# Performance work log

Hardware: AMD Instinct MI355X
Metric: run time of the kernel (lower is better)

## Reference

```python
import math
import jax, jax.numpy as jnp
from jax import lax

D_MODEL = 1024
BATCH = 8
SEQ = 4096
DEPTH = 2

CHUNK = 64
SSD_HEADS = 16
SSD_HEAD_DIM = 64
SSD_INNER = SSD_HEADS * SSD_HEAD_DIM
SSD_GROUPS = 2
SSD_STATE = 128
SSD_CONV = 4
SSD_CHUNK = CHUNK
SSD_CONV_DIM = SSD_INNER + 2 * SSD_GROUPS * SSD_STATE
SGU_BLOCK = 128
SGU_GROUPS = 8
SGU_WIDTH = 1024
SGU_GROUP_DIM = SGU_WIDTH // SGU_GROUPS
EVEN_IN = SSD_INNER + SSD_CONV_DIM + SSD_HEADS + 2 * SGU_WIDTH
EVEN_MIX = SSD_INNER + SGU_WIDTH
DIFF_HEADS = 8
DIFF_HEAD_DIM = 64
DIFF_V_DIM = 2 * DIFF_HEAD_DIM
DIFF_QK = DIFF_HEADS * 2 * DIFF_HEAD_DIM
Q_BLOCK = 128
D_FF = 4 * D_MODEL
DEEPNORM_ALPHA = (2 * DEPTH) ** 0.25
DEEPNORM_BETA = (8 * DEPTH) ** -0.25
N_EVEN = (DEPTH + 1) // 2
N_ODD = DEPTH // 2
LN_EPS = 1e-5


def layer_norm(x, g, b):
    xf = x.astype(jnp.float32)
    mu = jnp.mean(xf, axis=-1, keepdims=True)
    var = jnp.mean(jnp.square(xf - mu), axis=-1, keepdims=True)
    y = (xf - mu) * lax.rsqrt(var + LN_EPS) * g.astype(jnp.float32) + b.astype(jnp.float32)
    return y.astype(x.dtype)


def rms_norm(x, w):
    xf = x.astype(jnp.float32)
    y = xf * lax.rsqrt(jnp.mean(jnp.square(xf), axis=-1, keepdims=True) + LN_EPS)
    return (y * w.astype(jnp.float32)).astype(x.dtype)


def causal_dwconv(x, w, b):
    c = x.shape[-1]
    y = lax.conv_general_dilated(x, w[:, None, :].astype(x.dtype), window_strides=(1,),
                                 padding=[(SSD_CONV - 1, 0)],
                                 dimension_numbers=('NWC', 'WIO', 'NWC'),
                                 feature_group_count=c)
    return y + b.astype(x.dtype)


def ssd_chunked_scan(x, dt, a, bm, cm):
    bsz, s, h, p = x.shape
    L = SSD_CHUNK
    nc = s // L
    g = SSD_GROUPS
    hg = h // g
    n = bm.shape[-1]
    xdt = (x * dt[..., None]).reshape(bsz, nc, L, g, hg, p)
    da = (dt * a).reshape(bsz, nc, L, g, hg)
    bm = bm.reshape(bsz, nc, L, g, n)
    cm = cm.reshape(bsz, nc, L, g, n)
    a_cs = jnp.cumsum(da, axis=2)
    causal = jnp.tril(jnp.ones((L, L), dtype=bool))
    seg = a_cs[:, :, :, None] - a_cs[:, :, None, :]
    decay = jnp.exp(jnp.where(causal[None, None, :, :, None, None], seg, -jnp.inf))
    cb = jnp.einsum('bctgn,bcsgn->bctsg', cm, bm)
    y_diag = jnp.einsum('bctsgh,bcsghp->bctghp', cb[..., None] * decay, xdt)
    state_decay = jnp.exp(a_cs[:, :, -1:] - a_cs)
    chunk_states = jnp.einsum('bclgn,bclgh,bclghp->bcghpn', bm, state_decay, xdt)
    chunk_decay = jnp.exp(a_cs[:, :, -1])

    def step(state, inp):
        s_c, d_c = inp
        return d_c[..., None, None] * state + s_c, state

    h0 = jnp.zeros((bsz, g, hg, p, n), jnp.float32)
    _, prev = lax.scan(step, h0, (jnp.moveaxis(chunk_states, 1, 0), jnp.moveaxis(chunk_decay, 1, 0)))
    prev = jnp.moveaxis(prev, 0, 1)
    y_off = jnp.einsum('bctgn,bcghpn,bctgh->bctghp', cm, prev, jnp.exp(a_cs))
    return (y_diag + y_off).reshape(bsz, s, h, p)


def ssd_mixer(z, xbc, dt_raw, conv_w, conv_b, dt_bias, a_log, d_skip, norm_w):
    bsz, s, _ = z.shape
    f32 = jnp.float32
    xbc = jax.nn.silu(causal_dwconv(xbc, conv_w, conv_b))
    xs, bm, cm = jnp.split(xbc, [SSD_INNER, SSD_INNER + SSD_GROUPS * SSD_STATE], axis=-1)
    xs = xs.astype(f32).reshape(bsz, s, SSD_HEADS, SSD_HEAD_DIM)
    bm = bm.astype(f32).reshape(bsz, s, SSD_GROUPS, SSD_STATE)
    cm = cm.astype(f32).reshape(bsz, s, SSD_GROUPS, SSD_STATE)
    dt = jax.nn.softplus(dt_raw.astype(f32) + dt_bias.astype(f32))
    a = -jnp.exp(a_log.astype(f32))
    y = ssd_chunked_scan(xs, dt, a, bm, cm) + xs * d_skip.astype(f32)[:, None]
    y = y.reshape(bsz, s, SSD_INNER) * jax.nn.silu(z.astype(f32))
    yg = y.reshape(bsz, s, SSD_GROUPS, SSD_INNER // SSD_GROUPS)
    yg = yg * lax.rsqrt(jnp.mean(jnp.square(yg), axis=-1, keepdims=True) + LN_EPS)
    y = yg.reshape(bsz, s, SSD_INNER) * norm_w.astype(f32)
    return y.astype(z.dtype)


def sgu_mixer(proj, ln_g, ln_b, w_s, b_s):
    bsz, s, _ = proj.shape
    u, v = jnp.split(jax.nn.gelu(proj, approximate=False), 2, axis=-1)
    v = layer_norm(v, ln_g, ln_b)
    nb = s // SGU_BLOCK
    v = v.reshape(bsz, nb, SGU_BLOCK, SGU_GROUPS, SGU_GROUP_DIM)
    cpos = jnp.arange(SGU_BLOCK) // CHUNK
    mask = cpos[:, None] >= cpos[None, :]
    w = jnp.where(mask[None], w_s, jnp.zeros_like(w_s))
    mixed = jnp.einsum('gts,bnsgc->bntgc', w, v) + b_s.T[None, None, :, :, None]
    return u * mixed.reshape(bsz, s, SGU_WIDTH)


def alibi_slopes(n_heads):
    return jnp.exp2(-8.0 * jnp.arange(1, n_heads + 1, dtype=jnp.float32) / n_heads)


def diff_attention(x, w_qkv, lq1, lk1, lq2, lk2, subln_w, w_out, lambda_init):
    bsz, s, _ = x.shape
    f32 = jnp.float32
    qkv = x @ w_qkv
    q, k, v = jnp.split(qkv, [DIFF_QK, 2 * DIFF_QK], axis=-1)
    q = q.reshape(bsz, s, DIFF_HEADS, 2, DIFF_HEAD_DIM)
    k = k.reshape(bsz, s, DIFF_HEADS, 2, DIFF_HEAD_DIM)
    v = v.reshape(bsz, s, DIFF_HEADS, DIFF_V_DIM)
    lam = (jnp.exp(jnp.sum(lq1.astype(f32) * lk1.astype(f32)))
           - jnp.exp(jnp.sum(lq2.astype(f32) * lk2.astype(f32))) + lambda_init)
    slopes = alibi_slopes(DIFF_HEADS)
    nb = s // Q_BLOCK
    qb = jnp.moveaxis(q.reshape(bsz, nb, Q_BLOCK, DIFF_HEADS, 2, DIFF_HEAD_DIM), 1, 0)
    k_pos = jnp.arange(s)
    scale = DIFF_HEAD_DIM ** -0.5

    def block(args):
        q_i, i = args
        q_pos = i * Q_BLOCK + jnp.arange(Q_BLOCK)
        sc = jnp.einsum('bqhmd,bkhmd->bhmqk', q_i, k, preferred_element_type=f32) * scale
        dist = jnp.abs(q_pos[:, None] - k_pos[None, :]).astype(f32)
        allowed = (k_pos[None, :] // CHUNK) <= (q_pos[:, None] // CHUNK)
        bias = jnp.where(allowed[None], -slopes[:, None, None] * dist[None], -jnp.inf)
        pr = jax.nn.softmax(sc + bias[None, :, None], axis=-1)
        attn = pr[:, :, 0] - lam * pr[:, :, 1]
        return jnp.einsum('bhqk,bkhe->bqhe', attn.astype(v.dtype), v)

    o = lax.map(block, (qb, jnp.arange(nb)))
    o = jnp.moveaxis(o, 0, 1).reshape(bsz, s, DIFF_HEADS, DIFF_V_DIM)
    o = rms_norm(o, subln_w) * (1.0 - lambda_init)
    return o.reshape(bsz, s, DIFF_HEADS * DIFF_V_DIM) @ w_out


def setup_inputs(seed: int = 0) -> dict:
    key = jax.random.key(seed)
    ks = jax.random.split(key, 28)
    f32 = jnp.float32

    def nrm(k, shape, sd):
        return sd * jax.random.normal(k, shape, f32)

    x = jax.random.normal(ks[0], (BATCH, SEQ, D_MODEL), f32)
    even_w_in = nrm(ks[1], (N_EVEN, D_MODEL, EVEN_IN), D_MODEL ** -0.5)
    even_conv_w = nrm(ks[2], (N_EVEN, SSD_CONV, SSD_CONV_DIM), SSD_CONV ** -0.5)
    even_conv_b = nrm(ks[3], (N_EVEN, SSD_CONV_DIM), 0.01)
    dt0 = jnp.exp(jax.random.uniform(ks[4], (N_EVEN, SSD_HEADS), f32, math.log(1e-3), math.log(1e-1)))
    even_dt_bias = dt0 + jnp.log(-jnp.expm1(-dt0))
    even_a_log = jnp.log(jax.random.uniform(ks[5], (N_EVEN, SSD_HEADS), f32, 1.0, 16.0))
    even_d = 1.0 + nrm(ks[6], (N_EVEN, SSD_HEADS), 0.1)
    even_ssd_norm_w = 1.0 + nrm(ks[7], (N_EVEN, SSD_INNER), 0.02)
    even_sgu_ln_g = 1.0 + nrm(ks[8], (N_EVEN, SGU_WIDTH), 0.02)
    even_sgu_ln_b = nrm(ks[9], (N_EVEN, SGU_WIDTH), 0.02)
    even_sgu_w = nrm(ks[10], (N_EVEN, SGU_GROUPS, SGU_BLOCK, SGU_BLOCK), 0.5 * SGU_BLOCK ** -0.5)
    even_sgu_b = 1.0 + nrm(ks[11], (N_EVEN, SGU_GROUPS, SGU_BLOCK), 0.02)
    even_w_out = nrm(ks[12], (N_EVEN, EVEN_MIX, D_MODEL), EVEN_MIX ** -0.5 * DEEPNORM_BETA)
    w_qk = nrm(ks[13], (N_ODD, D_MODEL, 2 * DIFF_QK), D_MODEL ** -0.5)
    w_v = nrm(ks[14], (N_ODD, D_MODEL, DIFF_HEADS * DIFF_V_DIM), D_MODEL ** -0.5 * DEEPNORM_BETA)
    odd_w_qkv = jnp.concatenate([w_qk, w_v], axis=-1)
    odd_lambda_q1 = nrm(ks[15], (N_ODD, DIFF_HEAD_DIM), 0.1)
    odd_lambda_k1 = nrm(ks[16], (N_ODD, DIFF_HEAD_DIM), 0.1)
    odd_lambda_q2 = nrm(ks[17], (N_ODD, DIFF_HEAD_DIM), 0.1)
    odd_lambda_k2 = nrm(ks[18], (N_ODD, DIFF_HEAD_DIM), 0.1)
    odd_subln_w = 1.0 + nrm(ks[19], (N_ODD, DIFF_V_DIM), 0.02)
    odd_w_out = nrm(ks[20], (N_ODD, DIFF_HEADS * DIFF_V_DIM, D_MODEL),
                    (DIFF_HEADS * DIFF_V_DIM) ** -0.5 * DEEPNORM_BETA)
    ln_mix_g = 1.0 + nrm(ks[21], (DEPTH, D_MODEL), 0.02)
    ln_mix_b = nrm(ks[22], (DEPTH, D_MODEL), 0.02)
    ln_ffn_g = 1.0 + nrm(ks[23], (DEPTH, D_MODEL), 0.02)
    ln_ffn_b = nrm(ks[24], (DEPTH, D_MODEL), 0.02)
    mlp_w_up = nrm(ks[25], (DEPTH, D_MODEL, D_FF), D_MODEL ** -0.5 * DEEPNORM_BETA)
    mlp_w_down = nrm(ks[26], (DEPTH, D_FF, D_MODEL), D_FF ** -0.5 * DEEPNORM_BETA)
    return {'x': x, 'even_w_in': even_w_in, 'even_conv_w': even_conv_w, 'even_conv_b': even_conv_b,
            'even_dt_bias': even_dt_bias, 'even_a_log': even_a_log, 'even_d': even_d,
            'even_ssd_norm_w': even_ssd_norm_w, 'even_sgu_ln_g': even_sgu_ln_g,
            'even_sgu_ln_b': even_sgu_ln_b, 'even_sgu_w': even_sgu_w, 'even_sgu_b': even_sgu_b,
            'even_w_out': even_w_out, 'odd_w_qkv': odd_w_qkv, 'odd_lambda_q1': odd_lambda_q1,
            'odd_lambda_k1': odd_lambda_k1, 'odd_lambda_q2': odd_lambda_q2, 'odd_lambda_k2': odd_lambda_k2,
            'odd_subln_w': odd_subln_w, 'odd_w_out': odd_w_out, 'ln_mix_g': ln_mix_g, 'ln_mix_b': ln_mix_b,
            'ln_ffn_g': ln_ffn_g, 'ln_ffn_b': ln_ffn_b, 'mlp_w_up': mlp_w_up, 'mlp_w_down': mlp_w_down}


def reference(x, even_w_in, even_conv_w, even_conv_b, even_dt_bias, even_a_log, even_d,
              even_ssd_norm_w, even_sgu_ln_g, even_sgu_ln_b, even_sgu_w, even_sgu_b, even_w_out,
              odd_w_qkv, odd_lambda_q1, odd_lambda_k1, odd_lambda_q2, odd_lambda_k2, odd_subln_w,
              odd_w_out, ln_mix_g, ln_mix_b, ln_ffn_g, ln_ffn_b, mlp_w_up, mlp_w_down):
    h = x
    split_pts = [SSD_INNER, SSD_INNER + SSD_CONV_DIM, SSD_INNER + SSD_CONV_DIM + SSD_HEADS]
    for l in range(DEPTH):
        i = l // 2
        if l % 2 == 0:
            proj = h @ even_w_in[i]
            z, xbc, dt_raw, sgu_in = jnp.split(proj, split_pts, axis=-1)
# ... rest of the reference not shown
```

## Files before the change

kernel.hip:

```cpp
#include <hip/hip_runtime.h>
#include <hip/hip_cooperative_groups.h>
#include <cstdio>
#include <cstdint>
namespace cg = cooperative_groups;
#define LAS __attribute__((address_space(3)))
namespace pg8 {
#define PG8_LAS __attribute__((address_space(3)))
typedef unsigned short bf16_t;
typedef short bf16x8 __attribute__((ext_vector_type(8)));
typedef float f32x4 __attribute__((ext_vector_type(4)));
typedef unsigned u32x4 __attribute__((ext_vector_type(4)));
constexpr int BM = 256, BK = 64, HALF = 128, HTB = HALF * BK * 2  , STAGE_BYTES = 8 * HTB, NXCD = 8, WGM = 8;

__host__ __device__ __forceinline__ int lds_byte(int r, int c) { const int st = (r >> 4) * 2 + (c >> 5), rr = r & 15, cc = c & 31, ob = rr * 64 + cc * 2; return st * 1024 + (ob ^ (((ob >> 9) & 1) << 5)); }
__host__ __device__ __forceinline__ void stage_rc(int b, int& R, int& C) { const int st = b / 1024, sb = b % 1024, swz = sb ^ (((sb >> 9) & 1) << 5); R = (st >> 1) * 16 + swz / 64; C = (st & 1) * 32 + (swz % 64) / 2; }
__host__ __device__ __forceinline__ int perm32(int rho) { const int n = rho >> 4, i = rho & 15; return 8 * (i >> 2) + 4 * n + (i & 3); }

struct Unit { int pm, pn; };
struct Gemm { const bf16_t* A; const bf16_t* Bt; int M, N, K; };

struct StaticOrder {
    int nM, nN, nwg, G, c;
    __host__ __device__ void init(int M, int N, int G_, int c_) { nM = M / BM; nN = N / BM; nwg = nM * nN; G = G_; c = c_; }
    __host__ __device__ bool next(int i, Unit& u) const {
// ... 302 lines not shown
#define REP_ATTN 1
#endif
#ifndef REP_MIX
#define REP_MIX 1
#endif

constexpr size_t MiB = 1u << 20;
constexpr size_t WS_WIN = 1 * MiB, WS_WOUT0 = 11 * MiB, WS_WUP0 = 15 * MiB, WS_WDN0 = 23 * MiB, WS_WQK = 31 * MiB, WS_WV = 35 * MiB,
                 WS_WO1 = 37 * MiB, WS_WUP1 = 39 * MiB, WS_WDN1 = 47 * MiB, WS_SGUW = 55 * MiB;
constexpr size_t WS_XB = 64 * MiB;
constexpr size_t WS_BIG = 128 * MiB;
constexpr size_t WS_XBC = 384 * MiB;
constexpr size_t WS_DT = 480 * MiB;
constexpr size_t WS_END = 482 * MiB;

__device__ __forceinline__ unsigned pk2(float lo, float hi) { f32x2_t v = {lo, hi}; bf16x2_t b = __builtin_convertvector(v, bf16x2_t); return __builtin_bit_cast(unsigned, b); }
__device__ __forceinline__ float bflo(unsigned u) { return __uint_as_float(u << 16); }
__device__ __forceinline__ float bfhi(unsigned u) { return __uint_as_float(u & 0xffff0000u); }
__device__ __forceinline__ float bf2f(bf16_t h) { return __uint_as_float((unsigned)h << 16); }
__device__ __forceinline__ bf16_t f2bf(float f) { return (bf16_t)(pk2(f, 0.f) & 0xffffu); }
__device__ __forceinline__ float wave_sum(float v) {
#pragma unroll
    for (int o = 1; o < 64; o <<= 1) v += __shfl_xor(v, o);
    return v;
}
__device__ __forceinline__ float sigmoidf_(float x) { return 1.0f / (1.0f + __expf(-x)); }
#define MFMA16(a, b, c) __builtin_amdgcn_mfma_f32_16x16x32_bf16((a), (b), (c), 0, 0, 0)
#define MFMA32(a, b, c) __builtin_amdgcn_mfma_f32_32x32x16_bf16((a), (b), (c), 0, 0, 0)

__device__ __forceinline__ void tr_item(const float* W, int ld, int c0, bf16_t* WT, int K, int row0, float scale, LAS float* scr, int kb, int nb, int lane) {
    const int k0 = 64 * kb, n0 = 32 * nb;
#pragma unroll 8
    for (int i = 0; i < 32; ++i) { const int kk = 2 * i + (lane >> 5); scr[kk * 33 + (lane & 31)] = W[(size_t)(k0 + kk) * ld + c0 + n0 + (lane & 31)] * scale; }
    asm volatile("s_waitcnt lgkmcnt(0)" ::: "memory");
    const int c = lane & 7;
#pragma unroll
    for (int j = 0; j < 4; ++j) { const int n = (lane >> 3) + 8 * j; const LAS float* s = scr + (8 * c) * 33 + n;
        u32x4 o; o.x = pk2(s[0 * 33], s[1 * 33]); o.y = pk2(s[2 * 33], s[3 * 33]); o.z = pk2(s[4 * 33], s[5 * 33]); o.w = pk2(s[6 * 33], s[7 * 33]);
        *(u32x4*)(WT + (size_t)(row0 + n0 + n) * K + k0 + 8 * c) = o; }
    asm volatile("s_waitcnt lgkmcnt(0)" ::: "memory");
}
struct P0Args { const float *x, *w_in, *w_out0, *w_up, *w_dn, *w_qkv, *w_o1, *sgu_w; unsigned char* ws; };
__device__ __forceinline__ void p0_prologue(LAS unsigned char* lds, const P0Args& a, int G) {
    const int tid = threadIdx.x, lane = tid & 63, wid = __builtin_amdgcn_readfirstlane(tid >> 6);
    LAS float* scr = (LAS float*)(lds + wid * 16384);
    const int gw = blockIdx.x * NWAVES + wid, NGW = G * NWAVES;
    bf16_t* WIN = (bf16_t*)(a.ws + WS_WIN);
#define TR_MAT(src, ld, c0, ncols, dst, K, row0, scale) { const int nblk = (ncols) / 32, nit = ((K) / 64) * nblk; \
        if (r < nit) { tr_item((src), (ld), (c0), (dst), (K), (row0), (scale), scr, r / nblk, r % nblk, lane); continue; } r -= nit; }
    constexpr int NIT = 16 * 80 + 16 * 64 + 32 * 32 + 2 * (16 * 128) + 2 * (64 * 32) + 16 * 32 + 16 * 32 + 16 * 32 + 16 * 32;
    for (int it = gw; it < NIT; it += NGW) {
        int r = it;
        TR_MAT(a.w_in, 4624, 0, 2560, WIN, 1024, 0, 1.f)
        TR_MAT(a.w_in, 4624, 2576, 2048, WIN, 1024, 2560, 1.f)
        TR_MAT(a.w_out0, 1024, 0, 1024, (bf16_t*)(a.ws + WS_WOUT0), 2048, 0, 1.f)
        TR_MAT(a.w_up, 4096, 0, 4096, (bf16_t*)(a.ws + WS_WUP0), 1024, 0, 1.f)
        TR_MAT(a.w_up + (size_t)1024 * 4096, 4096, 0, 4096, (bf16_t*)(a.ws + WS_WUP1), 1024, 0, 1.f)
        TR_MAT(a.w_dn, 1024, 0, 1024, (bf16_t*)(a.ws + WS_WDN0), 4096, 0, 1.f)
        TR_MAT(a.w_dn + (size_t)4096 * 1024, 1024, 0, 1024, (bf16_t*)(a.ws + WS_WDN1), 4096, 0, 1.f)
        TR_MAT(a.w_qkv, 3072, 0, 1024, (bf16_t*)(a.ws + WS_WQK), 1024, 0, QSCALE)
        TR_MAT(a.w_qkv, 3072, 1024, 1024, (bf16_t*)(a.ws + WS_WQK), 1024, 1024, 1.f)
        TR_MAT(a.w_qkv, 3072, 2048, 1024, (bf16_t*)(a.ws + WS_WV), 1024, 0, 1.f)
        TR_MAT(a.w_o1, 1024, 0, 1024, (bf16_t*)(a.ws + WS_WO1), 1024, 0, 1.f)
    }
#undef TR_MAT
    const size_t gt = (size_t)blockIdx.x * NTHR + tid, NGT = (size_t)G * NTHR;
    for (size_t i = gt; i < (size_t)256 * 1024; i += NGT) { const int n = (int)(i >> 10), k = (int)(i & 1023);
        WIN[(size_t)(4608 + n) * 1024 + k] = n < 16 ? f2bf(a.w_in[(size_t)k * 4624 + 2560 + n]) : (bf16_t)0; }
    bf16_t* SW = (bf16_t*)(a.ws + WS_SGUW);
    for (size_t i = gt; i < (size_t)8 * 128 * 128; i += NGT) { const int s = (int)(i & 127), t = (int)((i >> 7) & 127);
        SW[i] = ((t >> 6) >= (s >> 6)) ? f2bf(a.sgu_w[i]) : (bf16_t)0; }
    bf16_t* XB = (bf16_t*)(a.ws + WS_XB);
    for (size_t i = gt; i < (size_t)M * DM / 8; i += NGT) { const f32x4 v0 = *(const f32x4*)(a.x + i * 8), v1 = *(const f32x4*)(a.x + i * 8 + 4);
        u32x4 o; o.x = pk2(v0[0], v0[1]); o.y = pk2(v0[2], v0[3]); o.z = pk2(v1[0], v1[1]); o.w = pk2(v1[2], v1[3]); *(u32x4*)(XB + i * 8) = o; }
}

__device__ __forceinline__ void ln_phase(float* buf, bf16_t* xb, const float* g, const float* b, int G) {
    const int tid = threadIdx.x, lane = tid & 63, wid = tid >> 6;
    const int gw = blockIdx.x * NWAVES + wid, NGW = G * NWAVES;
    f32x4 gv[4], bv[4];
#pragma unroll
    for (int j = 0; j < 4; ++j) { gv[j] = *(const f32x4*)(g + lane * 4 + 256 * j); bv[j] = *(const f32x4*)(b + lane * 4 + 256 * j); }
    for (int m = gw; m < M; m += NGW) {
        float* row = buf + (size_t)m * DM + lane * 4;
        f32x4 v[4]; float s = 0.f;
#pragma unroll
        for (int j = 0; j < 4; ++j) { v[j] = *(const f32x4*)(row + 256 * j); s += (v[j][0] + v[j][1]) + (v[j][2] + v[j][3]); }
        const float mean = wave_sum(s) * (1.f / DM); float s2 = 0.f;
#pragma unroll
        for (int j = 0; j < 4; ++j) { v[j] = v[j] - mean; s2 += (v[j][0] * v[j][0] + v[j][1] * v[j][1]) + (v[j][2] * v[j][2] + v[j][3] * v[j][3]); }
        const float rstd = 1.f / sqrtf(wave_sum(s2) * (1.f / DM) + LN_EPS);
        bf16_t* xr = xb + (size_t)m * DM + lane * 4;
#pragma unroll
        for (int j = 0; j < 4; ++j) { const f32x4 o = v[j] * rstd * gv[j] + bv[j]; *(f32x4*)(row + 256 * j) = o;
            u32x2 w; w.x = pk2(o[0], o[1]); w.y = pk2(o[2], o[3]); *(u32x2*)(xr + 256 * j) = w; }
    }
}

struct SsdArgs { const bf16_t* XBC; const float* DT; bf16_t* Y; const float *conv_w, *conv_b, *dt_bias, *a_log, *d_skip; };
__device__ __forceinline__ void ssd_load(u32x4 (&raw)[7], const bf16_t* XBC, int b, int c, int rr, int colg) {
#pragma unroll
    for (int i = 0; i < 7; ++i) { const int tr = c * 64 + 4 * rr - 3 + i;
        raw[i] = tr >= 0 ? *(const u32x4*)(XBC + (size_t)(b * SEQ + tr) * 1536 + colg) : (u32x4){0u, 0u, 0u, 0u}; }
}
__device__ __forceinline__ void ssd_conv_task(const u32x4 (&raw)[7], int cgi, int rr, const float (&wj)[4], LAS float* CW, LAS bf16_t* Bs, LAS bf16_t* Cs, LAS bf16_t* BsT,
                                              LAS bf16_t* xT, LAS bf16_t* xwT, LAS float* xs) {
    u32x4 pack[4];
#pragma unroll
    for (int ep = 0; ep < 4; ++ep) {
        float i0[7], i1[7];
#pragma unroll
        for (int i = 0; i < 7; ++i) { const unsigned u = raw[i][ep]; i0[i] = bflo(u); i1[i] = bfhi(u); }
        const int lc = cgi * 8 + 2 * ep;
        float w0[5], w1[5];
#pragma unroll
        for (int k = 0; k < 5; ++k) { w0[k] = CW[k * 288 + lc]; w1[k] = CW[k * 288 + lc + 1]; }
        float o0[4], o1[4];
#pragma unroll
        for (int j = 0; j < 4; ++j) { float a = w0[4], c = w1[4];
#pragma unroll
            for (int k = 0; k < 4; ++k) { a += w0[k] * i0[j + k]; c += w1[k] * i1[j + k]; }
            o0[j] = a * sigmoidf_(a); o1[j] = c * sigmoidf_(c); }
#pragma unroll
        for (int j = 0; j < 4; ++j) pack[j][ep] = pk2(o0[j], o1[j]);
        if (cgi < 4) {
            const int p = cgi * 8 + 2 * ep;
#pragma unroll
            for (int j = 0; j < 4; ++j) { xs[(4 * rr + j) * 33 + p] = o0[j]; xs[(4 * rr + j) * 33 + p + 1] = o1[j]; }
            *(LAS u32x2*)(xT + p * 72 + 4 * rr) = (u32x2){pk2(o0[0], o0[1]), pk2(o0[2], o0[3])};
            *(LAS u32x2*)(xT + (p + 1) * 72 + 4 * rr) = (u32x2){pk2(o1[0], o1[1]), pk2(o1[2], o1[3])};
            *(LAS u32x2*)(xwT + p * 72 + 4 * rr) = (u32x2){pk2(o0[0] * wj[0], o0[1] * wj[1]), pk2(o0[2] * wj[2], o0[3] * wj[3])};
            *(LAS u32x2*)(xwT + (p + 1) * 72 + 4 * rr) = (u32x2){pk2(o1[0] * wj[0], o1[1] * wj[1]), pk2(o1[2] * wj[2], o1[3] * wj[3])};
        } else if (cgi < 20) {
            const int n = (cgi - 4) * 8 + 2 * ep;
            *(LAS u32x2*)(BsT + n * 72 + 4 * rr) = (u32x2){pk2(o0[0], o0[1]), pk2(o0[2], o0[3])};
            *(LAS u32x2*)(BsT + (n + 1) * 72 + 4 * rr) = (u32x2){pk2(o1[0], o1[1]), pk2(o1[2], o1[3])};
        }
    }
    if (cgi >= 4 && cgi < 20) {
#pragma unroll
        for (int j = 0; j < 4; ++j) *(LAS u32x4*)(Bs + (4 * rr + j) * 136 + (cgi - 4) * 8) = pack[j];
    } else if (cgi >= 20) {
#pragma unroll
        for (int j = 0; j < 4; ++j) *(LAS u32x4*)(Cs + (4 * rr + j) * 136 + (cgi - 20) * 8) = pack[j];
    }
}
__device__ __forceinline__ void ssd_phase(LAS unsigned char* lds, const SsdArgs& A, int G) {
    const int tid = threadIdx.x, lane = tid & 63, wid = __builtin_amdgcn_readfirstlane(tid >> 6), l15 = lane & 15, quad = lane >> 4;
    LAS float* CW = (LAS float*)(lds);
    LAS float* DTS = (LAS float*)(lds + 6144);
    LAS bf16_t* Bs = (LAS bf16_t*)(lds + 8192);
    LAS bf16_t* Cs = Bs + 64 * 136;
    LAS bf16_t* BsT = Cs + 64 * 136;
    LAS bf16_t* xT = BsT + 128 * 72;
    LAS bf16_t* xwT = xT + 32 * 72;
    LAS bf16_t* Lm = xwT + 32 * 72;
    LAS bf16_t* St = Lm + 64 * 72;
    LAS float* xs = (LAS float*)(St + 32 * 136);
    for (int item = blockIdx.x; item < 256; item += G) {
        const int b = item >> 5, h = (item >> 1) & 15, ph = item & 1, g = h >> 3;
        __syncthreads();
        for (int idx = tid; idx < 5 * 288; idx += NTHR) { const int k = idx / 288, lc = idx % 288;
            const int col = lc < 32 ? h * 64 + ph * 32 + lc : (lc < 160 ? 1024 + g * 128 + (lc - 32) : 1280 + g * 128 + (lc - 160));
            CW[idx] = k < 4 ? A.conv_w[k * 1536 + col] : A.conv_b[col]; }
        for (int idx = tid; idx < 32 * 136 / 2; idx += NTHR) ((LAS unsigned*)St)[idx] = 0u;
        const float a_h = -__expf(A.a_log[h]), dtb = A.dt_bias[h], Dh = A.d_skip[h];
        const int cg0 = tid % 36, rr0 = tid / 36, cg1 = (tid + 512) % 36, rr1 = (tid + 512) / 36;
        const int colg0 = cg0 < 4 ? h * 64 + ph * 32 + cg0 * 8 : (cg0 < 20 ? 1024 + g * 128 + (cg0 - 4) * 8 : 1280 + g * 128 + (cg0 - 20) * 8);
        const int colg1 = cg1 < 4 ? h * 64 + ph * 32 + cg1 * 8 : (cg1 < 20 ? 1024 + g * 128 + (cg1 - 4) * 8 : 1280 + g * 128 + (cg1 - 20) * 8);
        u32x4 raw0[7], raw1[7]; float dtraw;
        ssd_load(raw0, A.XBC, b, 0, rr0, colg0);
        if (tid < 64) ssd_load(raw1, A.XBC, b, 0, rr1, colg1);
        dtraw = A.DT[(size_t)(b * SEQ + lane) * 16 + h];
        f32x4 state[2]; state[0] = (f32x4){0.f, 0.f, 0.f, 0.f}; state[1] = (f32x4){0.f, 0.f, 0.f, 0.f};
        __syncthreads();
        for (int c = 0; c < 64; ++c) {
            const int rowbase = b * SEQ + c * 64;
            const float xdt = dtraw + dtb; const float dtv = xdt > 20.f ? xdt : log1pf(__expf(xdt));
            float acs = dtv * a_h;
#pragma unroll
            for (int off = 1; off < 64; off <<= 1) { const float t = __shfl_up(acs, off); if (lane >= off) acs += t; }
            const float acs63 = __shfl(acs, 63);
            const float wl = dtv * __expf(acs63 - acs);
            if (wid == 0) { DTS[lane] = dtv; DTS[64 + lane] = acs; DTS[128 + lane] = __expf(acs); }
            float wj0[4], wj1[4];
#pragma unroll
            for (int j = 0; j < 4; ++j) { wj0[j] = __shfl(wl, (4 * rr0 + j) & 63); wj1[j] = __shfl(wl, (4 * rr1 + j) & 63); }
            ssd_conv_task(raw0, cg0, rr0, wj0, CW, Bs, Cs, BsT, xT, xwT, xs);
            if (tid < 64) ssd_conv_task(raw1, cg1, rr1, wj1, CW, Bs, Cs, BsT, xT, xwT, xs);
            __syncthreads();
            if (c < 63) { ssd_load(raw0, A.XBC, b, c + 1, rr0, colg0); if (tid < 64) ssd_load(raw1, A.XBC, b, c + 1, rr1, colg1);
                dtraw = A.DT[(size_t)(rowbase + 64 + lane) * 16 + h]; }
            { const int ti = wid & 3, sjb = (wid >> 2) * 2;
#pragma unroll
              for (int q = 0; q < 2; ++q) { const int sj = sjb + q; f32x4 acc = (f32x4){0.f, 0.f, 0.f, 0.f};
                if (sj <= ti) {
#pragma unroll
                    for (int kk = 0; kk < 4; ++kk) { const bf16x8 av = *(const LAS bf16x8*)(Cs + (16 * ti + l15) * 136 + kk * 32 + quad * 8);
                        const bf16x8 bv = *(const LAS bf16x8*)(Bs + (16 * sj + l15) * 136 + kk * 32 + quad * 8); acc = MFMA16(av, bv, acc); }
                }
                const int s = 16 * sj + l15; const float acs_s = DTS[64 + s], dt_s = DTS[s];
#pragma unroll
                for (int r = 0; r < 4; ++r) { const int t = 16 * ti + 4 * quad + r; const float acs_t = DTS[64 + t];
                    const float v = (s <= t) ? acc[r] * __expf(acs_t - acs_s) * dt_s : 0.f; Lm[t * 72 + s] = f2bf(v); } } }
            __syncthreads();
            { const int ti = wid & 3, pj = wid >> 2; f32x4 accd = (f32x4){0.f, 0.f, 0.f, 0.f}, acco = (f32x4){0.f, 0.f, 0.f, 0.f};
#pragma unroll
              for (int kk = 0; kk < 2; ++kk) { const bf16x8 av = *(const LAS bf16x8*)(Lm + (16 * ti + l15) * 72 + kk * 32 + quad * 8);
                  const bf16x8 bv = *(const LAS bf16x8*)(xT + (16 * pj + l15) * 72 + kk * 32 + quad * 8); accd = MFMA16(av, bv, accd); }
#pragma unroll
              for (int kk = 0; kk < 4; ++kk) { const bf16x8 av = *(const LAS bf16x8*)(Cs + (16 * ti + l15) * 136 + kk * 32 + quad * 8);
                  const bf16x8 bv = *(const LAS bf16x8*)(St + (16 * pj + l15) * 136 + kk * 32 + quad * 8); acco = MFMA16(av, bv, acco); }
              const int p = 16 * pj + l15;
#pragma unroll
              for (int r = 0; r < 4; ++r) { const int t = 16 * ti + 4 * quad + r; const float y = accd[r] + DTS[128 + t] * acco[r] + Dh * xs[t * 33 + p];
                  A.Y[(size_t)(rowbase + t) * 1024 + h * 64 + ph * 32 + p] = f2bf(y); } }
            const int pi = wid & 1, njb = (wid >> 1) * 2; const float dec = __expf(acs63);
#pragma unroll
            for (int q = 0; q < 2; ++q) { const int nj = njb + q; f32x4 acc = (f32x4){0.f, 0.f, 0.f, 0.f};
#pragma unroll
                for (int kk = 0; kk < 2; ++kk) { const bf16x8 av = *(const LAS bf16x8*)(xwT + (16 * pi + l15) * 72 + kk * 32 + quad * 8);
                    const bf16x8 bv = *(const LAS bf16x8*)(BsT + (16 * nj + l15) * 72 + kk * 32 + quad * 8); acc = MFMA16(av, bv, acc); }
                state[q] = state[q] * dec + acc; }
            __syncthreads();
#pragma unroll
            for (int q = 0; q < 2; ++q)
#pragma unroll
                for (int r = 0; r < 4; ++r) St[(16 * pi + 4 * quad + r) * 136 + 16 * (njb + q) + l15] = f2bf(state[q][r]);
        }
    }
}

struct MixArgs { const bf16_t *Y, *Z, *UV, *SW; bf16_t* MIX; const float *norm_w, *ln_g, *ln_b, *sgu_b; };
__device__ __forceinline__ void mix_phase(LAS unsigned char* lds, const MixArgs& A, int G) {
    const int tid = threadIdx.x, lane = tid & 63, wid = __builtin_amdgcn_readfirstlane(tid >> 6), l15 = lane & 15, quad = lane >> 4;
    LAS float* stats = (LAS float*)lds;
    LAS bf16_t* VnT0 = (LAS bf16_t*)(lds + 1024);
    for (int u = blockIdx.x; u < M / 128; u += G) {
        const int m0 = u * 128;
        __syncthreads();
        for (int rr = wid; rr < 128; rr += NWAVES) {
            const size_t m = (size_t)(m0 + rr);
#pragma unroll
            for (int gi = 0; gi < 2; ++gi) {
                const int col = gi * 512 + lane * 8;
                const u32x4 yv = *(const u32x4*)(A.Y + m * 1024 + col), zv = *(const u32x4*)(A.Z + m * 1024 + col);
                float v[8]; float ss = 0.f;
#pragma unroll
                for (int e = 0; e < 4; ++e) { const float z0 = bflo(zv[e]), z1 = bfhi(zv[e]); v[2 * e] = bflo(yv[e]) * z0 * sigmoidf_(z0); v[2 * e + 1] = bfhi(yv[e]) * z1 * sigmoidf_(z1);
                    ss += v[2 * e] * v[2 * e] + v[2 * e + 1] * v[2 * e + 1]; }
                const float rs = 1.f / sqrtf(wave_sum(ss) * (1.f / 512.f) + LN_EPS);
                const f32x4 w0 = *(const f32x4*)(A.norm_w + col), w1 = *(const f32x4*)(A.norm_w + col + 4);
                u32x4 o; o.x = pk2(v[0] * rs * w0[0], v[1] * rs * w0[1]); o.y = pk2(v[2] * rs * w0[2], v[3] * rs * w0[3]);
                o.z = pk2(v[4] * rs * w1[0], v[5] * rs * w1[1]); o.w = pk2(v[6] * rs * w1[2], v[7] * rs * w1[3]);
                *(u32x4*)(A.MIX + m * 2048 + col) = o;
            }
            { const bf16_t* vr = A.UV + m * 2048 + 1024;
              const u32x4 a0 = *(const u32x4*)(vr + lane * 8), a1 = *(const u32x4*)(vr + 512 + lane * 8);
              float v[16]; float s = 0.f;
#pragma unroll
              for (int e = 0; e < 4; ++e) { v[2 * e] = bflo(a0[e]); v[2 * e + 1] = bfhi(a0[e]); v[8 + 2 * e] = bflo(a1[e]); v[8 + 2 * e + 1] = bfhi(a1[e]); }
#pragma unroll
              for (int e = 0; e < 16; ++e) s += v[e];
              const float mean = wave_sum(s) * (1.f / 1024.f); float s2 = 0.f;
#pragma unroll
              for (int e = 0; e < 16; ++e) { const float d = v[e] - mean; s2 += d * d; }
              const float rstd = 1.f / sqrtf(wave_sum(s2) * (1.f / 1024.f) + LN_EPS);
              if (lane == 0) { stats[2 * rr] = mean; stats[2 * rr + 1] = rstd; } }
        }
        __syncthreads();
        for (int gi = 0; gi < 8; ++gi) {
            LAS bf16_t* buf = VnT0 + (gi & 1) * (128 * 136);
#pragma unroll
            for (int i = 0; i < 4; ++i) { const int task = tid + NTHR * i, s = task & 127, cgp = task >> 7;
                const u32x4 vv = *(const u32x4*)(A.UV + (size_t)(m0 + s) * 2048 + 1024 + gi * 128 + cgp * 8);
                const float mean = stats[2 * s], rstd = stats[2 * s + 1];
                const f32x4 g0 = *(const f32x4*)(A.ln_g + gi * 128 + cgp * 8), g1 = *(const f32x4*)(A.ln_g + gi * 128 + cgp * 8 + 4);
                const f32x4 b0 = *(const f32x4*)(A.ln_b + gi * 128 + cgp * 8), b1 = *(const f32x4*)(A.ln_b + gi * 128 + cgp * 8 + 4);
#pragma unroll
                for (int e = 0; e < 4; ++e) { const float gA = e < 2 ? g0[2 * e] : g1[2 * e - 4], gB = e < 2 ? g0[2 * e + 1] : g1[2 * e - 3];
                    const float bA = e < 2 ? b0[2 * e] : b1[2 * e - 4], bB = e < 2 ? b0[2 * e + 1] : b1[2 * e - 3];
                    buf[(cgp * 8 + 2 * e) * 136 + s] = f2bf((bflo(vv[e]) - mean) * rstd * gA + bA);
                    buf[(cgp * 8 + 2 * e + 1) * 136 + s] = f2bf((bfhi(vv[e]) - mean) * rstd * gB + bB); } }
            __syncthreads();
            bf16x8 af[4];
#pragma unroll
            for (int kk = 0; kk < 4; ++kk) af[kk] = *(const bf16x8*)(A.SW + (size_t)gi * 16384 + (16 * wid + l15) * 128 + kk * 32 + quad * 8);
            float bias[4];
#pragma unroll
            for (int r = 0; r < 4; ++r) bias[r] = A.sgu_b[gi * 128 + 16 * wid + 4 * quad + r];
#pragma unroll 2
            for (int cj = 0; cj < 8; ++cj) { f32x4 acc = (f32x4){0.f, 0.f, 0.f, 0.f};
#pragma unroll
                for (int kk = 0; kk < 4; ++kk) { const bf16x8 bv = *(const LAS bf16x8*)(buf + (16 * cj + l15) * 136 + kk * 32 + quad * 8); acc = MFMA16(af[kk], bv, acc); }
#pragma unroll
                for (int r = 0; r < 4; ++r) { const size_t m = (size_t)(m0 + 16 * wid + 4 * quad + r); const int c = gi * 128 + 16 * cj + l15;
                    const float uval = bf2f(A.UV[m * 2048 + c]); A.MIX[m * 2048 + 1024 + c] = f2bf(uval * (acc[r] + bias[r])); } }
        }
    }
}

struct AttnArgs { const bf16_t *QK, *VT; bf16_t* AO; const float *lq1, *lk1, *lq2, *lk2, *subw; };
__device__ __forceinline__ int crow(int i, int hh) { return (i & 3) + 8 * (i >> 2) + 4 * hh; }
__device__ __forceinline__ void attn_phase(LAS unsigned char* lds, const AttnArgs& A, int G) {
    const int tid = threadIdx.x, lane = tid & 63, wid = __builtin_amdgcn_readfirstlane(tid >> 6), r = lane & 31, hh = lane >> 5;
    const int map = wid & 1, rg = wid >> 1;
    const float lam = __expf(wave_sum(A.lq1[lane] * A.lk1[lane])) - __expf(wave_sum(A.lq2[lane] * A.lk2[lane])) + LAMBDA_INIT;
    LAS bf16_t* Kbuf = (LAS bf16_t*)lds;
    LAS bf16_t* Vbuf = (LAS bf16_t*)(lds + 34816);
    LAS float* wsf = (LAS float*)(lds + 71680) + wid * 64;
    LAS float* XCH = (LAS float*)lds + rg * 4096;
    for (int vb = blockIdx.x; vb < 256; vb += G) {
        const int bh = vb >> 2, b = bh >> 3, h = bh & 7, sx = vb & 3;
        const float slope2 = exp2f(-(float)(h + 1)) * LOG2E;
        const int rowb = b * SEQ;
        for (int ui = 0; ui < 8; ++ui) {
            const int qb = (ui & 1) ? 8 * (ui >> 1) + 7 - sx : 8 * (ui >> 1) + sx;
            const int q0 = qb * 128, qc = 2 * qb + (rg >> 1), T0 = 2 * qb + 1;
            bf16x8 qf[4];
#pragma unroll
            for (int s = 0; s < 4; ++s) qf[s] = *(const bf16x8*)(A.QK + (size_t)(rowb + q0 + 32 * rg + r) * 2048 + h * 128 + map * 64 + 16 * s + 8 * hh);
            f32x16 O[4];
#pragma unroll
            for (int db = 0; db < 4; ++db)
#pragma unroll
                for (int i = 0; i < 16; ++i) O[db][i] = 0.f;
            float m_run = 0.f, l_run = 0.f;
            const int krow0 = tid >> 4, kcp = tid & 15, vd0 = tid >> 3, vcp = tid & 7;
            const bf16_t* ksrc = A.QK + (size_t)(rowb + krow0) * 2048 + 1024 + h * 128 + kcp * 8;
            const bf16_t* vsrc = A.VT + (size_t)(h * 128 + vd0) * M + rowb + vcp * 8;
            u32x4 kr0, kr1, vr0, vr1;
#define ATT_LOAD(kt) do { kr0 = *(const u32x4*)(ksrc + (size_t)((kt) * 64) * 2048); kr1 = *(const u32x4*)(ksrc + (size_t)((kt) * 64 + 32) * 2048); \
                          vr0 = *(const u32x4*)(vsrc + (kt) * 64); vr1 = *(const u32x4*)(vsrc + (size_t)64 * M + (kt) * 64); } while (0)
#define ATT_WRITE(bufi) do { *(LAS u32x4*)(Kbuf + (bufi) * (64 * 136) + krow0 * 136 + kcp * 8) = kr0; *(LAS u32x4*)(Kbuf + (bufi) * (64 * 136) + (krow0 + 32) * 136 + kcp * 8) = kr1; \
                             *(LAS u32x4*)(Vbuf + (bufi) * (128 * 72) + vd0 * 72 + vcp * 8) = vr0; *(LAS u32x4*)(Vbuf + (bufi) * (128 * 72) + (vd0 + 64) * 72 + vcp * 8) = vr1; } while (0)
            __syncthreads();
            ATT_LOAD(T0); ATT_WRITE(0);
            __syncthreads();
            int cur = 0;
            for (int kt = T0; kt >= 0; --kt) {
                if (kt > 0) ATT_LOAD(kt - 1);
                if (kt <= qc) {
                    const LAS bf16_t* Kb = Kbuf + cur * (64 * 136); const LAS bf16_t* Vb = Vbuf + cur * (128 * 72);
                    f32x16 sv[2];
                    {
                        float s2v = slope2; asm volatile("" : "+v"(s2v));
                        const float dlane = (float)(q0 + 32 * rg + r - kt * 64 - 4 * hh);
                        const float a_lane = -slope2 * dlane - m_run;
#pragma unroll
                        for (int kb = 0; kb < 2; ++kb) {
#pragma unroll
                            for (int i = 0; i < 16; ++i) sv[kb][i] = __builtin_fmaf(s2v, (float)(32 * kb + (i & 3) + 8 * (i >> 2)), a_lane);
#pragma unroll
                            for (int s = 0; s < 4; ++s) { const bf16x8 av = *(const LAS bf16x8*)(Kb + (32 * kb + r) * 136 + map * 64 + 16 * s + 8 * hh); sv[kb] = MFMA32(av, qf[s], sv[kb]); }
                        }
                        const bool diag = (kt == qc);
                        if (diag) {
                            const float s22 = 2.f * slope2;
#pragma unroll
                            for (int kb = 0; kb < 2; ++kb)
#pragma unroll
                                for (int i = 0; i < 16; ++i) sv[kb][i] = __builtin_fmaf(s22, fminf(dlane - (float)(32 * kb + (i & 3) + 8 * (i >> 2)), 0.f), sv[kb][i]);
                        }
                        float mx = -1e30f;
#pragma unroll
                        for (int kb = 0; kb < 2; ++kb)
#pragma unroll
                            for (int i = 0; i < 16; ++i) mx = fmaxf(mx, sv[kb][i]);
                        mx = fmaxf(mx, __shfl_xor(mx, 32));
                        if (diag || __any(mx > 6.0f)) {
                            const float dl = diag ? mx : fmaxf(mx, 0.f); m_run += dl;
                            const float alpha = __builtin_amdgcn_exp2f(-dl); l_run *= alpha;
                            if (hh == 0) wsf[r] = alpha;
#pragma unroll
                            for (int kb = 0; kb < 2; ++kb)
#pragma unroll
                                for (int i = 0; i < 16; ++i) sv[kb][i] -= dl;
                            if (!diag) {
#pragma unroll
                                for (int i = 0; i < 16; ++i) { const float al = wsf[crow(i, hh)];
#pragma unroll
                                    for (int db = 0; db < 4; ++db) O[db][i] *= al; }
                            }
                        }
                    }
                    float ps = 0.f;
#pragma unroll
                    for (int kb = 0; kb < 2; ++kb)
#pragma unroll
                        for (int i = 0; i < 16; ++i) { const float p = __builtin_amdgcn_exp2f(sv[kb][i]); sv[kb][i] = p; ps += p; }
                    l_run += ps;
#pragma unroll
                    for (int s2 = 0; s2 < 4; ++s2) { const int kb = s2 >> 1, hf = s2 & 1;
                        u32x4 pw; pw.x = pk2(sv[kb][8 * hf + 0], sv[kb][8 * hf + 1]); pw.y = pk2(sv[kb][8 * hf + 2], sv[kb][8 * hf + 3]);
                        pw.z = pk2(sv[kb][8 * hf + 4], sv[kb][8 * hf + 5]); pw.w = pk2(sv[kb][8 * hf + 6], sv[kb][8 * hf + 7]);
                        const bf16x8 pa = __builtin_bit_cast(bf16x8, pw);
#pragma unroll
                        for (int db = 0; db < 4; ++db) { const LAS bf16_t* vp = Vb + (32 * db + r) * 72 + 32 * kb + 16 * hf + 4 * hh;
                            const u32x2 lo = *(const LAS u32x2*)(vp), hi = *(const LAS u32x2*)(vp + 8);
                            u32x4 vw; vw.x = lo.x; vw.y = lo.y; vw.z = hi.x; vw.w = hi.y;
                            O[db] = MFMA32(pa, __builtin_bit_cast(bf16x8, vw), O[db]); } }
                }
                if (kt > 0) ATT_WRITE(cur ^ 1);
                __syncthreads();
                cur ^= 1;
            }
#undef ATT_LOAD
#undef ATT_WRITE
            const float l_tot = l_run + __shfl_xor(l_run, 32);
            if (hh == 0) wsf[32 + r] = 1.f / l_tot;
#pragma unroll
            for (int i = 0; i < 16; ++i) { const float li = wsf[32 + crow(i, hh)];
#pragma unroll
                for (int db = 0; db < 4; ++db) O[db][i] *= li; }
            if (map == 1) {
#pragma unroll
                for (int db = 0; db < 4; ++db)
#pragma unroll
                    for (int i = 0; i < 16; ++i) XCH[(db * 16 + i) * 64 + lane] = O[db][i];
            }
            __syncthreads();
            if (map == 0) {
                float ss[16];
#pragma unroll
                for (int i = 0; i < 16; ++i) { float a = 0.f;
#pragma unroll
                    for (int db = 0; db < 4; ++db) { const float o = O[db][i] - lam * XCH[(db * 16 + i) * 64 + lane]; O[db][i] = o; a += o * o; }
                    ss[i] = a; }
#pragma unroll
                for (int i = 0; i < 16; ++i) {
#pragma unroll
                    for (int o = 1; o < 32; o <<= 1) ss[i] += __shfl_xor(ss[i], o);
                    ss[i] = (1.f - LAMBDA_INIT) / sqrtf(ss[i] * (1.f / 128.f) + LN_EPS); }
#pragma unroll
                for (int db = 0; db < 4; ++db) { const float w = A.subw[32 * db + r];
#pragma unroll
                    for (int i = 0; i < 16; ++i) A.AO[(size_t)(rowb + q0 + 32 * rg + crow(i, hh)) * 1024 + h * 128 + 32 * db + r] = f2bf(O[db][i] * ss[i] * w); }
            }
        }
    }
}

struct Args { const float* in[26]; float* out; unsigned char* ws; int ph_lo, ph_hi; };
__global__ void __launch_bounds__(NTHR, 2) mega_fwd(Args args) {
    extern __shared__ __attribute__((aligned(16))) unsigned char lds_raw[];
    LAS unsigned char* lds = (LAS unsigned char*)lds_raw;
    cg::grid_group grid = cg::this_grid();
    const int G = gridDim.x;
    unsigned char* ws = args.ws;
    float* out = args.out;
    bf16_t* XB = (bf16_t*)(ws + WS_XB);
    bf16_t* MIX = (bf16_t*)(ws + WS_BIG);
    bf16_t* UV = (bf16_t*)(ws + WS_BIG + 128 * MiB);
    bf16_t* FF = (bf16_t*)(ws + WS_BIG);
    bf16_t* QK = (bf16_t*)(ws + WS_BIG);
    bf16_t* VT = (bf16_t*)(ws + WS_BIG + 128 * MiB);
    bf16_t* AO = (bf16_t*)(ws + WS_BIG + 192 * MiB);
    bf16_t* XBC = (bf16_t*)(ws + WS_XBC);
    float* DT = (float*)(ws + WS_DT);
    bf16_t* Zb = (bf16_t*)out;
    bf16_t* Yb = (bf16_t*)out + (size_t)M * 1024;
    const int lo = args.ph_lo, hi = args.ph_hi;
    if (threadIdx.x < 4) ((LAS unsigned*)(lds + LDS_BYTES - 16))[threadIdx.x] = 0u;
    __syncthreads();
    const XcdBarrier xbar = xcd_barrier_post((unsigned*)ws, (volatile LAS unsigned*)(lds + LDS_BYTES - 16));
#ifndef ONLY
#define EN(k) 1
#else
#define EN(k) ((ONLY)==(k))
#endif
#define IN(k) (EN(k) && lo <= (k) && (k) < hi)
#define SEAM(k) do { if ((k) + 1 < hi) { for (int rs_ = 0; rs_ < REP_SYNC; ++rs_) { if ((k) == 0) grid.sync(); else xcd_barrier(xbar); } } } while (0)
#define GEMM_RES(k, Aop, Wt, Kdim, rbase) if (IN(k)) { pg8::Gemm g{(Aop), (const bf16_t*)(ws + (Wt)), M, 1024, (Kdim)}; pg8::StaticOrder S; S.init(M, 1024, G, (int)blockIdx.x); \
        pg8::EpiRes E{(rbase), out, ALPHA}; pg8::gemm_phase<pg8::EpiRes, pg8::StaticOrder, true, true>(lds, g, S, E); SEAM(k); }
#define GEMM_UP(k, Wt) if (IN(k)) { pg8::Gemm g{XB, (const bf16_t*)(ws + (Wt)), M, 4096, 1024}; pg8::StaticOrder S; S.init(M, 4096, G, (int)blockIdx.x); \
        pg8::EpiPlain<2> E{FF, 4096}; pg8::gemm_phase<pg8::EpiPlain<2>, pg8::StaticOrder, true, true>(lds, g, S, E); SEAM(k); }
#define LNPH(k, gi, bi, l) if (IN(k)) { ln_phase(out, XB, args.in[gi] + (l) * 1024, args.in[bi] + (l) * 1024, G); SEAM(k); }
    if (IN(0)) { P0Args a{args.in[0], args.in[1], args.in[12], args.in[24], args.in[25], args.in[13], args.in[19], args.in[10], ws}; for (int rep = 0; rep < REP_P0; ++rep) p0_prologue(lds, a, G); SEAM(0); }
    if (IN(1)) { pg8::Gemm g{XB, (const bf16_t*)(ws + WS_WIN), M, 4864, 1024}; pg8::StaticOrder S; S.init(M, 4864, G, (int)blockIdx.x);
                 pg8::EpiInProj E{Zb, XBC, UV, DT}; pg8::gemm_phase<pg8::EpiInProj, pg8::StaticOrder, true, true>(lds, g, S, E); SEAM(1); }
    if (IN(2)) { SsdArgs a{XBC, DT, Yb, args.in[2], args.in[3], args.in[4], args.in[5], args.in[6]}; for (int rep = 0; rep < REP_SSD; ++rep) ssd_phase(lds, a, G); SEAM(2); }
    if (IN(3)) { MixArgs a{Yb, Zb, UV, (const bf16_t*)(ws + WS_SGUW), MIX, args.in[7], args.in[8], args.in[9], args.in[11]}; for (int rep = 0; rep < REP_MIX; ++rep) mix_phase(lds, a, G); SEAM(3); }
    GEMM_RES(4, MIX, WS_WOUT0, 2048, args.in[0])
    LNPH(5, 20, 21, 0)
    GEMM_UP(6, WS_WUP0)
    GEMM_RES(7, FF, WS_WDN0, 4096, out)
    LNPH(8, 22, 23, 0)
    if (IN(9)) { pg8::Gemm g{XB, (const bf16_t*)(ws + WS_WQK), M, 2048, 1024}; pg8::StaticOrder S; S.init(M, 2048, G, (int)blockIdx.x);
                 pg8::EpiPlain<0> E{QK, 2048}; pg8::gemm_phase<pg8::EpiPlain<0>, pg8::StaticOrder, true, true>(lds, g, S, E); SEAM(9); }
    if (IN(10)) { pg8::Gemm g{(const bf16_t*)(ws + WS_WV), XB, 1024, M, 1024}; pg8::StaticOrder S; S.init(1024, M, G, (int)blockIdx.x);
                 pg8::EpiPlain<0> E{VT, M}; pg8::gemm_phase<pg8::EpiPlain<0>, pg8::StaticOrder, true, true>(lds, g, S, E); SEAM(10); }
    if (IN(11)) { AttnArgs a{QK, VT, AO, args.in[14], args.in[15], args.in[16], args.in[17], args.in[18]}; for (int rep = 0; rep < REP_ATTN; ++rep) attn_phase(lds, a, G); SEAM(11); }
    GEMM_RES(12, AO, WS_WO1, 1024, out)
    LNPH(13, 20, 21, 1)
    GEMM_UP(14, WS_WUP1)
    GEMM_RES(15, FF, WS_WDN1, 4096, out)
    LNPH(16, 22, 23, 1)
}

extern "C" void kernel_launch(void* const* d_in, const int* in_sizes, int n_in, void* d_out, int out_size, void* d_ws, size_t ws_size, hipStream_t stream) {
    static int grid = 0;
    if (grid == 0) {
        if (n_in != 26 || out_size != M * DM || ws_size < WS_END) { fprintf(stderr, "kernel_launch: unexpected shapes (n_in %d out %d ws %zu)\n", n_in, out_size, ws_size); grid = -1; return; }
        int dev = 0, cus = 0, per_cu = 0;
        hipGetDevice(&dev); hipDeviceGetAttribute(&cus, hipDeviceAttributeMultiprocessorCount, dev);
        if (hipFuncSetAttribute((const void*)mega_fwd, hipFuncAttributeMaxDynamicSharedMemorySize, LDS_BYTES) != hipSuccess) { fprintf(stderr, "kernel_launch: hipFuncSetAttribute failed\n"); grid = -1; return; }
        if (hipOccupancyMaxActiveBlocksPerMultiprocessor(&per_cu, (const void*)mega_fwd, NTHR, LDS_BYTES) != hipSuccess || per_cu < 1) { fprintf(stderr, "kernel_launch: occupancy query gives %d\n", per_cu); per_cu = 1; }
        (void)hipGetLastError();
        grid = cus * (per_cu > 1 ? 1 : per_cu);
        if (grid <= 0) grid = 256;
    }
    if (grid < 0) return;
    Args a{};
    for (int i = 0; i < 26; ++i) a.in[i] = (const float*)d_in[i];
    a.out = (float*)d_out; a.ws = (unsigned char*)d_ws; a.ph_lo = 0; a.ph_hi = NPHASE;
    if (hipMemsetAsync(d_ws, 0, 16384, stream) != hipSuccess) { fprintf(stderr, "kernel_launch: memset failed\n"); return; }
    void* kargs[] = {&a};
    hipError_t e = hipLaunchCooperativeKernel((const void*)mega_fwd, dim3(grid), dim3(NTHR), kargs, LDS_BYTES, stream);
    if (e != hipSuccess) fprintf(stderr, "kernel_launch: cooperative launch failed: %s (grid %d)\n", hipGetErrorString(e), grid);
}
```

Baseline: 3.394 ms.

## Deepen attention K/V prefetch to two tiles and pre-permute V layout in LDS

Restructures the differential-attention key loop into a two-tile unrolled body with two register sets, so global loads for tile kt-2/kt-3 are issued a full tile earlier than before. V is written into LDS in a permuted layout so the PV MFMA operand can be read with one 16-byte LDS load instead of two 8-byte loads. Attention work items are also remapped across blocks when the grid is a multiple of 8, likely to spread heads/batches across XCDs. The extra register set raises VGPR pressure and may lower occupancy.

```diff
diff --git a/kernel.hip b/kernel.hip
--- a/kernel.hip
+++ b/kernel.hip
@@ -628,6 +628,62 @@
 
 struct AttnArgs { const bf16_t *QK, *VT; bf16_t* AO; const float *lq1, *lk1, *lq2, *lk2, *subw; };
 __device__ __forceinline__ int crow(int i, int hh) { return (i & 3) + 8 * (i >> 2) + 4 * hh; }
+__device__ __forceinline__ void attn_tile(const LAS bf16_t* Kb, const LAS bf16_t* Vb, LAS float* wsf, const bf16x8 (&qf)[4], f32x16 (&O)[4], float& m_run, float& l_run,
+                                          float slope2, int dpos  , bool diag, int map, int r, int hh) {
+    f32x16 sv[2];
+    float s2v = slope2; asm volatile("" : "+v"(s2v));
+    const float dlane = (float)dpos;
+    const float a_lane = -slope2 * dlane - m_run;
+#pragma unroll
+    for (int kb = 0; kb < 2; ++kb) {
+#pragma unroll
+        for (int i = 0; i < 16; ++i) sv[kb][i] = __builtin_fmaf(s2v, (float)(32 * kb + (i & 3) + 8 * (i >> 2)), a_lane);
+#pragma unroll
+        for (int s = 0; s < 4; ++s) { const bf16x8 av = *(const LAS bf16x8*)(Kb + (32 * kb + r) * 136 + map * 64 + 16 * s + 8 * hh); sv[kb] = MFMA32(av, qf[s], sv[kb]); }
+    }
+    if (diag) {
+        const float s22 = 2.f * slope2;
+#pragma unroll
+        for (int kb = 0; kb < 2; ++kb)
+#pragma unroll
+            for (int i = 0; i < 16; ++i) sv[kb][i] = __builtin_fmaf(s22, fminf(dlane - (float)(32 * kb + (i & 3) + 8 * (i >> 2)), 0.f), sv[kb][i]);
+    }
+    float mx = -1e30f;
+#pragma unroll
+    for (int kb = 0; kb < 2; ++kb)
+#pragma unroll
+        for (int i = 0; i < 16; ++i) mx = fmaxf(mx, sv[kb][i]);
+    mx = fmaxf(mx, __shfl_xor(mx, 32));
+    if (diag || __any(mx > 6.0f)) {
+        const float dl = diag ? mx : fmaxf(mx, 0.f); m_run += dl;
+        const float alpha = __builtin_amdgcn_exp2f(-dl); l_run *= alpha;
+        if (hh == 0) wsf[r] = alpha;
+#pragma unroll
+        for (int kb = 0; kb < 2; ++kb)
+#pragma unroll
+            for (int i = 0; i < 16; ++i) sv[kb][i] -= dl;
+        if (!diag) {
+#pragma unroll
+            for (int i = 0; i < 16; ++i) { const float al = wsf[crow(i, hh)];
+#pragma unroll
+                for (int db = 0; db < 4; ++db) O[db][i] *= al; }
+        }
+    }
+    float ps = 0.f;
+#pragma unroll
+    for (int kb = 0; kb < 2; ++kb)
+#pragma unroll
+        for (int i = 0; i < 16; ++i) { const float p = __builtin_amdgcn_exp2f(sv[kb][i]); sv[kb][i] = p; ps += p; }
+    l_run += ps;
+#pragma unroll
+    for (int s2 = 0; s2 < 4; ++s2) { const int kb = s2 >> 1, hf = s2 & 1;
+        u32x4 pw; pw.x = pk2(sv[kb][8 * hf + 0], sv[kb][8 * hf + 1]); pw.y = pk2(sv[kb][8 * hf + 2], sv[kb][8 * hf + 3]);
+        pw.z = pk2(sv[kb][8 * hf + 4], sv[kb][8 * hf + 5]); pw.w = pk2(sv[kb][8 * hf + 6], sv[kb][8 * hf + 7]);
+        const bf16x8 pa = __builtin_bit_cast(bf16x8, pw);
+#pragma unroll
+        for (int db = 0; db < 4; ++db) { const bf16x8 vf = *(const LAS bf16x8*)(Vb + (32 * db + r) * 72 + 32 * kb + 16 * hf + 8 * hh);
+            O[db] = MFMA32(pa, vf, O[db]); } }
+}
 __device__ __forceinline__ void attn_phase(LAS unsigned char* lds, const AttnArgs& A, int G) {
     const int tid = threadIdx.x, lane = tid & 63, wid = __builtin_amdgcn_readfirstlane(tid >> 6), r = lane & 31, hh = lane >> 5;
     const int map = wid & 1, rg = wid >> 1;
@@ -636,7 +692,8 @@
     LAS bf16_t* Vbuf = (LAS bf16_t*)(lds + 34816);
     LAS float* wsf = (LAS float*)(lds + 71680) + wid * 64;
     LAS float* XCH = (LAS float*)lds + rg * 4096;
-    for (int vb = blockIdx.x; vb < 256; vb += G) {
+    const int bx = (G % 8 == 0) ? (int)((blockIdx.x % 8) * (G / 8) + blockIdx.x / 8) : (int)blockIdx.x;
+    for (int vb = bx; vb < 256; vb += G) {
         const int bh = vb >> 2, b = bh >> 3, h = bh & 7, sx = vb & 3;
         const float slope2 = exp2f(-(float)(h + 1)) * LOG2E;
         const int rowb = b * SEQ;
@@ -655,81 +712,28 @@
             const int krow0 = tid >> 4, kcp = tid & 15, vd0 = tid >> 3, vcp = tid & 7;
             const bf16_t* ksrc = A.QK + (size_t)(rowb + krow0) * 2048 + 1024 + h * 128 + kcp * 8;
             const bf16_t* vsrc = A.VT + (size_t)(h * 128 + vd0) * M + rowb + vcp * 8;
-            u32x4 kr0, kr1, vr0, vr1;
-#define ATT_LOAD(kt) do { kr0 = *(const u32x4*)(ksrc + (size_t)((kt) * 64) * 2048); kr1 = *(const u32x4*)(ksrc + (size_t)((kt) * 64 + 32) * 2048); \
-                          vr0 = *(const u32x4*)(vsrc + (kt) * 64); vr1 = *(const u32x4*)(vsrc + (size_t)64 * M + (kt) * 64); } while (0)
-#define ATT_WRITE(bufi) do { *(LAS u32x4*)(Kbuf + (bufi) * (64 * 136) + krow0 * 136 + kcp * 8) = kr0; *(LAS u32x4*)(Kbuf + (bufi) * (64 * 136) + (krow0 + 32) * 136 + kcp * 8) = kr1; \
-                             *(LAS u32x4*)(Vbuf + (bufi) * (128 * 72) + vd0 * 72 + vcp * 8) = vr0; *(LAS u32x4*)(Vbuf + (bufi) * (128 * 72) + (vd0 + 64) * 72 + vcp * 8) = vr1; } while (0)
+            const int kdst = krow0 * 136 + kcp * 8, vdst = vd0 * 72 + 16 * (vcp >> 1) + 4 * (vcp & 1);
+            u32x4 ka0, ka1, va0, va1, kb0, kb1, vb0, vb1;
+#define ATT_LOAD(K0, K1, V0, V1, kt) do { K0 = *(const u32x4*)(ksrc + (size_t)((kt) * 64) * 2048); K1 = *(const u32x4*)(ksrc + (size_t)((kt) * 64 + 32) * 2048); \
+                          V0 = *(const u32x4*)(vsrc + (kt) * 64); V1 = *(const u32x4*)(vsrc + (size_t)64 * M + (kt) * 64); } while (0)
+#define ATT_WRITE(K0, K1, V0, V1, bufi) do { LAS bf16_t* kd_ = Kbuf + (bufi) * (64 * 136) + kdst; LAS bf16_t* vd_ = Vbuf + (bufi) * (128 * 72) + vdst; \
+                          *(LAS u32x4*)(kd_) = K0; *(LAS u32x4*)(kd_ + 32 * 136) = K1; \
+                          *(LAS u32x2*)(vd_) = (u32x2){V0.x, V0.y}; *(LAS u32x2*)(vd_ + 8) = (u32x2){V0.z, V0.w}; \
+                          *(LAS u32x2*)(vd_ + 64 * 72) = (u32x2){V1.x, V1.y}; *(LAS u32x2*)(vd_ + 64 * 72 + 8) = (u32x2){V1.z, V1.w}; } while (0)
             __syncthreads();
-            ATT_LOAD(T0); ATT_WRITE(0);
+            ATT_LOAD(ka0, ka1, va0, va1, T0); ATT_LOAD(kb0, kb1, vb0, vb1, T0 - 1);
+            ATT_WRITE(ka0, ka1, va0, va1, 0);
             __syncthreads();
-            int cur = 0;
-            for (int kt = T0; kt >= 0; --kt) {
-                if (kt > 0) ATT_LOAD(kt - 1);
-                if (kt <= qc) {
-                    const LAS bf16_t* Kb = Kbuf + cur * (64 * 136); const LAS bf16_t* Vb = Vbuf + cur * (128 * 72);
-                    f32x16 sv[2];
-                    {
-                        float s2v = slope2; asm volatile("" : "+v"(s2v));
-                        const float dlane = (float)(q0 + 32 * rg + r - kt * 64 - 4 * hh);
-                        const float a_lane = -slope2 * dlane - m_run;
-#pragma unroll
-                        for (int kb = 0; kb < 2; ++kb) {
-#pragma unroll
-                            for (int i = 0; i < 16; ++i) sv[kb][i] = __builtin_fmaf(s2v, (float)(32 * kb + (i & 3) + 8 * (i >> 2)), a_lane);
-#pragma unroll
-                            for (int s = 0; s < 4; ++s) { const bf16x8 av = *(const LAS bf16x8*)(Kb + (32 * kb + r) * 136 + map * 64 + 16 * s + 8 * hh); sv[kb] = MFMA32(av, qf[s], sv[kb]); }
-                        }
-                        const bool diag = (kt == qc);
-                        if (diag) {
-                            const float s22 = 2.f * slope2;
-#pragma unroll
-                            for (int kb = 0; kb < 2; ++kb)
-#pragma unroll
-                                for (int i = 0; i < 16; ++i) sv[kb][i] = __builtin_fmaf(s22, fminf(dlane - (float)(32 * kb + (i & 3) + 8 * (i >> 2)), 0.f), sv[kb][i]);
-                        }
-                        float mx = -1e30f;
-#pragma unroll
-                        for (int kb = 0; kb < 2; ++kb)
-#pragma unroll
-                            for (int i = 0; i < 16; ++i) mx = fmaxf(mx, sv[kb][i]);
-                        mx = fmaxf(mx, __shfl_xor(mx, 32));
-                        if (diag || __any(mx > 6.0f)) {
-                            const float dl = diag ? mx : fmaxf(mx, 0.f); m_run += dl;
-                            const float alpha = __builtin_amdgcn_exp2f(-dl); l_run *= alpha;
-                            if (hh == 0) wsf[r] = alpha;
-#pragma unroll
-                            for (int kb = 0; kb < 2; ++kb)
-#pragma unroll
-                                for (int i = 0; i < 16; ++i) sv[kb][i] -= dl;
-                            if (!diag) {
-#pragma unroll
-                                for (int i = 0; i < 16; ++i) { const float al = wsf[crow(i, hh)];
-#pragma unroll
-                                    for (int db = 0; db < 4; ++db) O[db][i] *= al; }
-                            }
-                        }
-                    }
-                    float ps = 0.f;
-#pragma unroll
-                    for (int kb = 0; kb < 2; ++kb)
-#pragma unroll
-                        for (int i = 0; i < 16; ++i) { const float p = __builtin_amdgcn_exp2f(sv[kb][i]); sv[kb][i] = p; ps += p; }
-                    l_run += ps;
-#pragma unroll
-                    for (int s2 = 0; s2 < 4; ++s2) { const int kb = s2 >> 1, hf = s2 & 1;
-                        u32x4 pw; pw.x = pk2(sv[kb][8 * hf + 0], sv[kb][8 * hf + 1]); pw.y = pk2(sv[kb][8 * hf + 2], sv[kb][8 * hf + 3]);
-                        pw.z = pk2(sv[kb][8 * hf + 4], sv[kb][8 * hf + 5]); pw.w = pk2(sv[kb][8 * hf + 6], sv[kb][8 * hf + 7]);
-                        const bf16x8 pa = __builtin_bit_cast(bf16x8, pw);
-#pragma unroll
-                        for (int db = 0; db < 4; ++db) { const LAS bf16_t* vp = Vb + (32 * db + r) * 72 + 32 * kb + 16 * hf + 4 * hh;
-                            const u32x2 lo = *(const LAS u32x2*)(vp), hi = *(const LAS u32x2*)(vp + 8);
-                            u32x4 vw; vw.x = lo.x; vw.y = lo.y; vw.z = hi.x; vw.w = hi.y;
-                            O[db] = MFMA32(pa, __builtin_bit_cast(bf16x8, vw), O[db]); } }
-                }
-                if (kt > 0) ATT_WRITE(cur ^ 1);
+            const int dq = q0 + 32 * rg + r - 4 * hh;
+            for (int kt = T0; kt >= 0; kt -= 2) {
+                if (kt >= 2) ATT_LOAD(ka0, ka1, va0, va1, kt - 2);
+                if (kt <= qc) attn_tile(Kbuf, Vbuf, wsf, qf, O, m_run, l_run, slope2, dq - kt * 64, kt == qc, map, r, hh);
+                ATT_WRITE(kb0, kb1, vb0, vb1, 1);
                 __syncthreads();
-                cur ^= 1;
+                if (kt >= 3) ATT_LOAD(kb0, kb1, vb0, vb1, kt - 3);
+                attn_tile(Kbuf + 64 * 136, Vbuf + 128 * 72, wsf, qf, O, m_run, l_run, slope2, dq - (kt - 1) * 64, kt - 1 == qc, map, r, hh);
+                if (kt >= 2) ATT_WRITE(ka0, ka1, va0, va1, 0);
+                __syncthreads();
             }
 #undef ATT_LOAD
 #undef ATT_WRITE
```

New measurement: 3.292 ms. 3.0% less time.
